# Optimization experiments

Measured on AMD Instinct MI355X. Metric: run time of the kernel, lower is better.

## Reference

```python
"""Hybrid streaming-encoder residual block (parallel head groups, Hymba-style).

One trunk layer:
  h  = x + W_out [ DiffAttn(group A heads) ; ConformerConv(group B channels) ]( RMSNorm(x) )
  y  = h + SwiGLU( RMSNorm(h) )
A single combined input projection produces the q/k/v columns of the
differential-attention head group and the GLU pointwise columns of the
Conformer-convolution channel group; both group outputs are concatenated and
passed through a single output projection (which also serves as the final
pointwise projection of the convolution module).

Inputs:  x (BATCH, SEQ, D_MODEL) float32, per-layer weights stacked on a leading DEPTH axis.
Output:  (BATCH, SEQ, D_MODEL)
"""
import math
import jax, jax.numpy as jnp
from jax import lax
import numpy as np

D_MODEL = 2048
BATCH = 4
SEQ = 8192
DEPTH = 1

CHUNK = 64
Q_BLOCK = 128
ATT_HEADS = 4
ATT_HEAD_DIM = 128
ATT_V_DIM = 2 * ATT_HEAD_DIM
ATT_WIDTH = ATT_HEADS * ATT_V_DIM
ROPE_THETA = 10000.0
CONV_CH = D_MODEL - ATT_WIDTH
CONV_WIDTH = 31
QK_COLS = ATT_HEADS * 2 * ATT_HEAD_DIM
IN_COLS = 2 * QK_COLS + ATT_WIDTH + 2 * CONV_CH
MIX_WIDTH = ATT_WIDTH + CONV_CH
FFN_HIDDEN = int(math.ceil(8 * D_MODEL / 3 / 256) * 256)
EPS = 1e-6
LN_EPS = 1e-5


def rms_norm(x, g, eps=EPS):
    xf = x.astype(jnp.float32)
    y = xf * lax.rsqrt(jnp.mean(xf * xf, axis=-1, keepdims=True) + eps)
    return (y * g.astype(jnp.float32)).astype(x.dtype)


def layer_norm(x, g, b, eps=LN_EPS):
    xf = x.astype(jnp.float32)
    mu = jnp.mean(xf, axis=-1, keepdims=True)
    var = jnp.mean(jnp.square(xf - mu), axis=-1, keepdims=True)
    y = (xf - mu) * lax.rsqrt(var + eps)
    return (y * g.astype(jnp.float32) + b.astype(jnp.float32)).astype(x.dtype)


def rope_tables(seq, dim):
    inv_freq = ROPE_THETA ** (-jnp.arange(0, dim, 2, dtype=jnp.float32) / dim)
    ang = jnp.arange(seq, dtype=jnp.float32)[:, None] * inv_freq[None, :]
    ang = jnp.concatenate([ang, ang], axis=-1)
    return jnp.cos(ang), jnp.sin(ang)


def apply_rope(t, cos, sin):
    half = t.shape[-1] // 2
    t1, t2 = t[..., :half], t[..., half:]
    rot = jnp.concatenate([-t2, t1], axis=-1)
    c = cos[None, :, None, None, :].astype(t.dtype)
    s = sin[None, :, None, None, :].astype(t.dtype)
    return t * c + rot * s


def diff_attention(q, k, v, lam):
    """q,k: (B,S,H,2,d) ; v: (B,S,H,E) ; lam: scalar. Block-causal chunk mask."""
    B, S, H, _, d = q.shape
    E = v.shape[-1]
    nb = S // Q_BLOCK
    scale = 1.0 / math.sqrt(d)
    qb = q.reshape(B, nb, Q_BLOCK, H, 2, d).transpose(1, 0, 2, 3, 4, 5)
    key_chunk = jnp.arange(S) // CHUNK

    def one_block(args):
        q_blk, i = args
        q_chunk = (i * Q_BLOCK + jnp.arange(Q_BLOCK)) // CHUNK
        s = jnp.einsum('bqhcd,bkhcd->bhcqk', q_blk, k).astype(jnp.float32) * scale
        mask = key_chunk[None, :] <= q_chunk[:, None]
        s = jnp.where(mask[None, None, None], s, -jnp.inf)
        p = jax.nn.softmax(s, axis=-1)
        w = p[:, :, 0] - lam * p[:, :, 1]
        return jnp.einsum('bhqk,bkhe->bqhe', w.astype(v.dtype), v)

    out = lax.map(one_block, (qb, jnp.arange(nb)))
    return out.transpose(1, 0, 2, 3, 4).reshape(B, S, H, E)


def causal_depthwise_conv(u, w, b):
    y = lax.conv_general_dilated(
        u, w.astype(u.dtype), window_strides=(1,), padding=[(CONV_WIDTH - 1, 0)],
        dimension_numbers=('NWC', 'WIO', 'NWC'), feature_group_count=u.shape[-1])
    return y + b.astype(u.dtype)


def setup_inputs(seed: int = 0) -> dict:
    key = jax.random.key(seed)
    ks = jax.random.split(key, 20)
    f32 = jnp.float32
    L = DEPTH
    d = ATT_HEAD_DIM
    nrm = lambda k, shape, s: jax.random.normal(k, shape, f32) * s
    return {
        "x": jax.random.normal(ks[0], (BATCH, SEQ, D_MODEL), f32),
        "norm1_g": 1.0 + nrm(ks[1], (L, D_MODEL), 0.02),
        "w_in": nrm(ks[2], (L, D_MODEL, IN_COLS), D_MODEL ** -0.5),
        "q_norm_g": 1.0 + nrm(ks[3], (L, d), 0.02),
        "k_norm_g": 1.0 + nrm(ks[4], (L, d), 0.02),
        "lambda_q1": nrm(ks[5], (L, d), 0.1),
        "lambda_k1": nrm(ks[6], (L, d), 0.1),
        "lambda_q2": nrm(ks[7], (L, d), 0.1),
        "lambda_k2": nrm(ks[8], (L, d), 0.1),
        "subln_g": 1.0 + nrm(ks[9], (L, ATT_V_DIM), 0.02),
        "conv_w": nrm(ks[10], (L, CONV_WIDTH, 1, CONV_CH), CONV_WIDTH ** -0.5),
        "conv_b": nrm(ks[11], (L, CONV_CH), 0.02),
        "conv_ln_g": 1.0 + nrm(ks[12], (L, CONV_CH), 0.02),
        "conv_ln_b": nrm(ks[13], (L, CONV_CH), 0.02),
        "w_out": nrm(ks[14], (L, MIX_WIDTH, D_MODEL), MIX_WIDTH ** -0.5),
        "norm2_g": 1.0 + nrm(ks[15], (L, D_MODEL), 0.02),
        "w_gate": nrm(ks[16], (L, D_MODEL, FFN_HIDDEN), D_MODEL ** -0.5),
        "w_up": nrm(ks[17], (L, D_MODEL, FFN_HIDDEN), D_MODEL ** -0.5),
        "w_down": nrm(ks[18], (L, FFN_HIDDEN, D_MODEL), FFN_HIDDEN ** -0.5),
    }


def reference(x, norm1_g, w_in, q_norm_g, k_norm_g, lambda_q1, lambda_k1,
              lambda_q2, lambda_k2, subln_g, conv_w, conv_b, conv_ln_g,
              conv_ln_b, w_out, norm2_g, w_gate, w_up, w_down):
    B, S, D = x.shape
    H, d = ATT_HEADS, ATT_HEAD_DIM
    cos, sin = rope_tables(S, d)
    h = x
    for l in range(DEPTH):
        lambda_init = 0.8 - 0.6 * math.exp(-0.3 * l)
        xn = rms_norm(h, norm1_g[l])
        proj = jnp.einsum('bsd,dn->bsn', xn, w_in[l].astype(xn.dtype))
        q, k, v, ga, gg = jnp.split(
            proj, np.cumsum([QK_COLS, QK_COLS, ATT_WIDTH, CONV_CH]).tolist(), axis=-1)
        q = q.reshape(B, S, H, 2, d)
        k = k.reshape(B, S, H, 2, d)
        v = v.reshape(B, S, H, ATT_V_DIM)
        q = apply_rope(rms_norm(q, q_norm_g[l]), cos, sin)
        k = apply_rope(rms_norm(k, k_norm_g[l]), cos, sin)
        lam = (jnp.exp(jnp.sum(lambda_q1[l].astype(jnp.float32) * lambda_k1[l].astype(jnp.float32)))
               - jnp.exp(jnp.sum(lambda_q2[l].astype(jnp.float32) * lambda_k2[l].astype(jnp.float32)))
               + lambda_init)
        att = diff_attention(q, k, v, lam)
        att = rms_norm(att, subln_g[l]) * (1.0 - lambda_init)
        att = att.reshape(B, S, ATT_WIDTH)
        u = ga * jax.nn.sigmoid(gg)
        u = causal_depthwise_conv(u, conv_w[l], conv_b[l])
        u = jax.nn.silu(layer_norm(u, conv_ln_g[l], conv_ln_b[l]))
        mixed = jnp.concatenate([att, u], axis=-1)
        h = h + jnp.einsum('bsm,md->bsd', mixed, w_out[l].astype(mixed.dtype))
        hn = rms_norm(h, norm2_g[l])
        a = jnp.einsum('bsd,df->bsf', hn, w_gate[l].astype(hn.dtype))
        bu = jnp.einsum('bsd,df->bsf', hn, w_up[l].astype(hn.dtype))
        h = h + jnp.einsum('bsf,fd->bsd', jax.nn.silu(a) * bu, w_down[l].astype(hn.dtype))
    return h
```

## Files before the change

### kernel.hip

```cpp
#include <hip/hip_runtime.h>
#include <hip/hip_cooperative_groups.h>
#include <cstdio>
#include <cstdint>
namespace pg8 {
#define PG8_LAS __attribute__((address_space(3)))
typedef unsigned short bf16_t;
typedef short bf16x8 __attribute__((ext_vector_type(8)));
typedef float f32x4 __attribute__((ext_vector_type(4)));
typedef unsigned u32x4 __attribute__((ext_vector_type(4)));
constexpr int BM = 256, BK = 64, HALF = 128, HTB = HALF * BK * 2  , STAGE_BYTES = 8 * HTB, NXCD = 8, WGM = 8;

__host__ __device__ __forceinline__ int lds_byte(int r, int c) { const int st = (r >> 4) * 2 + (c >> 5), rr = r & 15, cc = c & 31, ob = rr * 64 + cc * 2; return st * 1024 + (ob ^ (((ob >> 9) & 1) << 5)); }
__host__ __device__ __forceinline__ void stage_rc(int b, int& R, int& C) { const int st = b / 1024, sb = b % 1024, swz = sb ^ (((sb >> 9) & 1) << 5); R = (st >> 1) * 16 + swz / 64; C = (st & 1) * 32 + (swz % 64) / 2; }
__host__ __device__ __forceinline__ int perm32(int rho) { const int n = rho >> 4, i = rho & 15; return 8 * (i >> 2) + 4 * n + (i & 3); }

struct Unit { int pm, pn; };
struct Gemm { const bf16_t* A; const bf16_t* Bt; int M, N, K; };

struct StaticOrder {
    int nM, nN, nwg, G, c, rep;
    __host__ __device__ void init(int M, int N, int G_, int c_) { nM = M / BM; nN = N / BM; nwg = nM * nN; G = G_; c = c_; rep = 1; }
    __host__ __device__ bool next(int i, Unit& u) const {
        if (rep > 1) { const int cnt = (nwg - c + G - 1) / G; if (i >= cnt * rep) return false; i = i % cnt; }
        const long L = (long)i * G + c; if (L >= nwg) return false;
// ... 39 lines not shown
};
struct EpiPlain {
    static constexpr bool PERM = true, AFTER_DRAIN = false;
    bf16_t* O; int ldc;
    __device__ __forceinline__ void operator()(const f32x4 (&acc)[2][2][4][2], const Unit& u, int wr, int wc, int fr, int fq) const {
        const int row0 = u.pm * BM + wr * 64 + fr; bf16_t* base = O + u.pn * BM + wc * 32 + 8 * fq;
#pragma unroll
        for (int ai = 0; ai < 2; ++ai)
#pragma unroll
            for (int m = 0; m < 4; ++m) { bf16_t* rowp = base + (size_t)(row0 + ai * HALF + m * 16) * ldc;
#pragma unroll
                for (int bj = 0; bj < 2; ++bj) *(u32x4*)(rowp + bj * HALF) = pack8(acc[ai][bj][m][0], acc[ai][bj][m][1]); }
    }
};
struct EpiSwiGLU {
    static constexpr bool PERM = true, AFTER_DRAIN = false;
    bf16_t* O; int ldc;
    __device__ __forceinline__ void operator()(const f32x4 (&acc)[2][2][4][2], const Unit& u, int wr, int wc, int fr, int fq) const {
        const int row0 = u.pm * BM + wr * 64 + fr; bf16_t* base = O + u.pn * 128 + wc * 32 + 8 * fq;
#pragma unroll
        for (int ai = 0; ai < 2; ++ai)
#pragma unroll
            for (int m = 0; m < 4; ++m) { bf16_t* rowp = base + (size_t)(row0 + ai * HALF + m * 16) * ldc;
                f32x4 v[2];
#pragma unroll
                for (int n = 0; n < 2; ++n) { const f32x4 a = acc[ai][0][m][n], b = acc[ai][1][m][n];
                    v[n] = (f32x4){a[0] * sigmoid_fast(a[0]) * b[0], a[1] * sigmoid_fast(a[1]) * b[1], a[2] * sigmoid_fast(a[2]) * b[2], a[3] * sigmoid_fast(a[3]) * b[3]}; }
                *(u32x4*)rowp = pack8(v[0], v[1]); }
    }
};
struct EpiSwiGLUN {
    static constexpr bool PERM = true, AFTER_DRAIN = false;
    bf16_t* O; int ldc; const float* rss;
    __device__ __forceinline__ void operator()(const f32x4 (&acc)[2][2][4][2], const Unit& u, int wr, int wc, int fr, int fq) const {
        const int row0 = u.pm * BM + wr * 64 + fr; bf16_t* base = O + u.pn * 128 + wc * 32 + 8 * fq;
#pragma unroll
        for (int ai = 0; ai < 2; ++ai)
#pragma unroll
            for (int m = 0; m < 4; ++m) { const int row = row0 + ai * HALF + m * 16; bf16_t* rowp = base + (size_t)row * ldc;
                const f32x4 p0 = *(const f32x4*)(rss + (size_t)row * 8), p1 = *(const f32x4*)(rss + (size_t)row * 8 + 4);
                const float rs = 1.0f / sqrtf((((p0[0] + p0[1]) + (p0[2] + p0[3])) + ((p1[0] + p1[1]) + (p1[2] + p1[3]))) * (1.0f / 2048.0f) + 1e-6f);
                f32x4 v[2];
#pragma unroll
                for (int n = 0; n < 2; ++n) { const f32x4 a = acc[ai][0][m][n] * rs, b = acc[ai][1][m][n] * rs;
                    v[n] = (f32x4){a[0] * sigmoid_fast(a[0]) * b[0], a[1] * sigmoid_fast(a[1]) * b[1], a[2] * sigmoid_fast(a[2]) * b[2], a[3] * sigmoid_fast(a[3]) * b[3]}; }
                *(u32x4*)rowp = pack8(v[0], v[1]); }
    }
};
struct EpiSwiGLUR {
    static constexpr bool PERM = true, AFTER_DRAIN = false;
    bf16_t* O; int ldc; const float* rsv;
    __device__ __forceinline__ void operator()(const f32x4 (&acc)[2][2][4][2], const Unit& u, int wr, int wc, int fr, int fq) const {
        const int row0 = u.pm * BM + wr * 64 + fr; bf16_t* base = O + u.pn * 128 + wc * 32 + 8 * fq;
        float rs8[8];
#pragma unroll
        for (int i = 0; i < 8; ++i) rs8[i] = rsv[row0 + (i >> 2) * HALF + (i & 3) * 16];
#pragma unroll
        for (int ai = 0; ai < 2; ++ai)
#pragma unroll
            for (int m = 0; m < 4; ++m) { const int row = row0 + ai * HALF + m * 16; bf16_t* rowp = base + (size_t)row * ldc; const float rs = rs8[ai * 4 + m];
                f32x4 v[2];
#pragma unroll
                for (int n = 0; n < 2; ++n) { const f32x4 a = acc[ai][0][m][n] * rs, b = acc[ai][1][m][n] * rs;
                    v[n] = (f32x4){a[0] * sigmoid_fast(a[0]) * b[0], a[1] * sigmoid_fast(a[1]) * b[1], a[2] * sigmoid_fast(a[2]) * b[2], a[3] * sigmoid_fast(a[3]) * b[3]}; }
                *(u32x4*)rowp = pack8(v[0], v[1]); }
    }
};
struct EpiResNorm {
    static constexpr bool PERM = false, AFTER_DRAIN = false;
    const float* base; float* out; bf16_t* hb; float* rss; int ldc; PG8_LAS float* red;
    __device__ __forceinline__ void operator()(const f32x4 (&acc)[2][2][4][2], const Unit& u, int wr, int wc, int fr, int fq) const {
        const int row0 = u.pm * BM + wr * 64 + fr, col0 = u.pn * BM + wc * 32 + 4 * fq;
#pragma unroll
        for (int ai = 0; ai < 2; ++ai)
#pragma unroll
            for (int m = 0; m < 4; ++m) { const int row = row0 + ai * HALF + m * 16; const size_t off = (size_t)row * ldc + col0; float ss = 0.f;
#pragma unroll
                for (int bj = 0; bj < 2; ++bj)
#pragma unroll
                    for (int n = 0; n < 2; ++n) { const f32x4 h = *(const f32x4*)(base + off + bj * HALF + n * 16) + acc[ai][bj][m][n];
                        *(f32x4*)(out + off + bj * HALF + n * 16) = h; ss += (h[0] * h[0] + h[1] * h[1]) + (h[2] * h[2] + h[3] * h[3]);
                        unsigned long long w = (unsigned long long)cvt_pk_bf16(h[0], h[1]) | ((unsigned long long)cvt_pk_bf16(h[2], h[3]) << 32);
                        *(unsigned long long*)(hb + off + bj * HALF + n * 16) = w; }
                ss += __shfl_xor(ss, 16); ss += __shfl_xor(ss, 32);
                if (fq == 0) red[(ai * HALF + wr * 64 + m * 16 + fr) * 4 + wc] = ss; }
        asm volatile("s_waitcnt lgkmcnt(0)" ::: "memory"); __builtin_amdgcn_s_barrier(); asm volatile("" ::: "memory");
        { const int t = threadIdx.x; if (t < 256) { const f32x4 p = *(const PG8_LAS f32x4*)(red + t * 4); rss[(size_t)(u.pm * BM + t) * 8 + u.pn] = (p[0] + p[1]) + (p[2] + p[3]); } }
        asm volatile("s_waitcnt lgkmcnt(0)" ::: "memory"); __builtin_amdgcn_s_barrier(); asm volatile("" ::: "memory");
    }
};
struct EpiRes {
    static constexpr bool PERM = false, AFTER_DRAIN = false;
    const float* base; float* out; int ldc;
    __device__ __forceinline__ void operator()(const f32x4 (&acc)[2][2][4][2], const Unit& u, int wr, int wc, int fr, int fq) const {
        const int row0 = u.pm * BM + wr * 64 + fr, col0 = u.pn * BM + wc * 32 + 4 * fq;
#pragma unroll
        for (int ai = 0; ai < 2; ++ai)
#pragma unroll
            for (int m = 0; m < 4; ++m) { const size_t off = (size_t)(row0 + ai * HALF + m * 16) * ldc + col0;
#pragma unroll
                for (int bj = 0; bj < 2; ++bj)
#pragma unroll
                    for (int n = 0; n < 2; ++n) { const f32x4 b = *(const f32x4*)(base + off + bj * HALF + n * 16); *(f32x4*)(out + off + bj * HALF + n * 16) = b + acc[ai][bj][m][n]; } }
    }
};
template <class Epi, class Sched, bool ALIGN_EPI = false, bool SP2 = false>
__device__ __forceinline__ void gemm_phase(PG8_LAS unsigned char* lds, const Gemm g, const Sched& S, const Epi& E) {
    const int tid = threadIdx.x, wid = __builtin_amdgcn_readfirstlane(tid >> 6), lane = tid & 63, wr = wid >> 2, wc = wid & 3, fr = lane & 15, fq = lane >> 4;
    const int K = g.K, nt = K / BK;
    unsigned voffA[2], voffB[2];
#pragma unroll
    for (int i = 0; i < 2; ++i) { int R, C; stage_rc(tid * 16 + i * 8192, R, C); const int Rb = Epi::PERM ? ((R & ~31) + perm32(R & 31)) : R;
        voffA[i] = (unsigned)(R * K + C) * 2u; voffB[i] = (unsigned)(Rb * K + C) * 2u; }
    const size_t kstep = (size_t)(BK * 2);
    const size_t hstep = (size_t)HALF * K * 2;
    const size_t tstep = 2 * hstep;
    const unsigned ldsw = (unsigned)wid * 1024u;
    const int aoff = lds_byte(wr * 64 + fr, fq * 8), boff = lds_byte(wc * 32 + fr, fq * 8);
#define PG8_SA(b, h) (((b) * 2 + (h)) * HTB)
#define PG8_SB(b, h) ((4 + (b) * 2 + (h)) * HTB)
#define PG8_STAGE(bufoff, gbase, voff) do { _Pragma("unroll") for (int _i = 0; _i < 2; ++_i) \
        __builtin_amdgcn_global_load_lds((const unsigned*)((const char*)(gbase) + (voff)[_i]), (PG8_LAS unsigned*)(lds + (bufoff) + ldsw + _i * 8192), 16, 0, 0); } while (0)
#define PG8_LDA(dst, b, h) do { _Pragma("unroll") for (int m = 0; m < 4; ++m) _Pragma("unroll") for (int k = 0; k < 2; ++k) dst[m][k] = *(const PG8_LAS bf16x8*)(lds + PG8_SA(b, h) + aoff + m * 2048 + k * 1024); } while (0)
#define PG8_LDB(dst, b, h) do { _Pragma("unroll") for (int n = 0; n < 2; ++n) _Pragma("unroll") for (int k = 0; k < 2; ++k) dst[n][k] = *(const PG8_LAS bf16x8*)(lds + PG8_SB(b, h) + boff + n * 2048 + k * 1024); } while (0)
#define PG8_MMA(ai, bj, At, Bt) do { __builtin_amdgcn_s_setprio(1); _Pragma("unroll") for (int m = 0; m < 4; ++m) _Pragma("unroll") for (int n = 0; n < 2; ++n) _Pragma("unroll") for (int k = 0; k < 2; ++k) \
        acc[ai][bj][m][n] = __builtin_amdgcn_mfma_f32_16x16x32_bf16(Bt[n][k], At[m][k], acc[ai][bj][m][n], 0, 0, 0); __builtin_amdgcn_s_setprio(0); } while (0)
#define PG8_WAIT_V(n) asm volatile("s_waitcnt vmcnt(" #n ")" ::: "memory")
#define PG8_WAIT_L(n) asm volatile("s_waitcnt lgkmcnt(" #n ")" ::: "memory")
#define PG8_BAR __builtin_amdgcn_s_barrier()
#define PG8_SCHED __builtin_amdgcn_sched_barrier(0)
    Unit cur, nxt; int ui = 0;
    if (!S.next(0, cur)) return;
    f32x4 acc[2][2][4][2];
#pragma unroll
    for (int a = 0; a < 2; ++a)
#pragma unroll
        for (int b = 0; b < 2; ++b)
#pragma unroll
            for (int m = 0; m < 4; ++m)
#pragma unroll
                for (int n = 0; n < 2; ++n) acc[a][b][m][n] = (f32x4){0.f, 0.f, 0.f, 0.f};
    bf16x8 At[4][2], B0[2][2], B1[2][2];
    const char* cA = (const char*)g.A + (size_t)cur.pm * tstep; const char* cB = (const char*)g.Bt + (size_t)cur.pn * tstep;
    S.a_ready(cur);
    if constexpr (SP2) {
        PG8_STAGE(PG8_SB(0, 0), cB, voffB); PG8_STAGE(PG8_SB(0, 1), cB + hstep, voffB); PG8_STAGE(PG8_SA(0, 0), cA, voffA); PG8_STAGE(PG8_SA(0, 1), cA + hstep, voffA);
        if (wr == 1) PG8_BAR;
        PG8_WAIT_V(2); PG8_BAR;
        PG8_STAGE(PG8_SB(1, 0), cB + kstep, voffB); PG8_STAGE(PG8_SA(1, 0), cA + kstep, voffA); PG8_STAGE(PG8_SB(1, 1), cB + hstep + kstep, voffB);
        PG8_WAIT_V(6); PG8_BAR;
    } else {
        PG8_STAGE(PG8_SB(0, 0), cB, voffB); PG8_STAGE(PG8_SA(0, 0), cA, voffA); PG8_STAGE(PG8_SB(0, 1), cB + hstep, voffB); PG8_STAGE(PG8_SA(0, 1), cA + hstep, voffA);
        if (wr == 1) PG8_BAR;
        PG8_WAIT_V(4); PG8_BAR;
        PG8_STAGE(PG8_SB(1, 0), cB + kstep, voffB); PG8_STAGE(PG8_SA(1, 0), cA + kstep, voffA); PG8_STAGE(PG8_SB(1, 1), cB + hstep + kstep, voffB);
        PG8_WAIT_V(6); PG8_BAR;
    }
    for (;;) {
        const bool has_next = S.next(ui + 1, nxt);
        const char* nA = has_next ? (const char*)g.A + (size_t)nxt.pm * tstep : cA; const char* nB = has_next ? (const char*)g.Bt + (size_t)nxt.pn * tstep : cB;
        for (int t = 0; t < nt; t += 2) {
            const bool last = (t == nt - 2);
            const char* a1 = cA + (size_t)(t + 1) * kstep;
            const char* a2 = last ? nA : cA + (size_t)(t + 2) * kstep; const char* b2 = last ? nB : cB + (size_t)(t + 2) * kstep;
            const char* a3 = a2 + kstep; const char* b3 = b2 + kstep;
            if (last && has_next) S.a_ready(nxt);
            if constexpr (SP2) {
            PG8_LDB(B0, 0, 0); PG8_LDB(B1, 0, 1); PG8_SCHED; PG8_LDA(At, 0, 0); PG8_STAGE(PG8_SA(1, 1), a1 + hstep, voffA);
            PG8_WAIT_V(8); PG8_WAIT_L(0); PG8_BAR; PG8_MMA(0, 0, At, B0); PG8_MMA(0, 1, At, B1); PG8_BAR; PG8_SCHED;
            PG8_LDA(At, 0, 1); PG8_STAGE(PG8_SB(0, 0), b2, voffB); PG8_STAGE(PG8_SB(0, 1), b2 + hstep, voffB); PG8_STAGE(PG8_SA(0, 0), a2, voffA);
            PG8_WAIT_V(8); PG8_WAIT_L(0); PG8_BAR; PG8_MMA(1, 0, At, B0); PG8_MMA(1, 1, At, B1); PG8_BAR; PG8_SCHED;
            PG8_LDB(B0, 1, 0); PG8_LDB(B1, 1, 1); PG8_SCHED; PG8_LDA(At, 1, 0); PG8_STAGE(PG8_SA(0, 1), a2 + hstep, voffA);
            PG8_WAIT_V(8); PG8_WAIT_L(0); PG8_BAR; PG8_MMA(0, 0, At, B0); PG8_MMA(0, 1, At, B1); PG8_BAR; PG8_SCHED;
            PG8_LDA(At, 1, 1); PG8_STAGE(PG8_SB(1, 0), b3, voffB); PG8_STAGE(PG8_SB(1, 1), b3 + hstep, voffB); PG8_STAGE(PG8_SA(1, 0), a3, voffA);
            PG8_WAIT_V(8); PG8_WAIT_L(0); PG8_BAR; PG8_MMA(1, 0, At, B0); PG8_MMA(1, 1, At, B1); PG8_BAR; PG8_SCHED;
            } else {
            PG8_LDB(B0, 0, 0); PG8_SCHED; PG8_LDA(At, 0, 0); PG8_STAGE(PG8_SA(1, 1), a1 + hstep, voffA);
            PG8_WAIT_L(8); PG8_BAR; PG8_WAIT_L(0); PG8_MMA(0, 0, At, B0); PG8_BAR; PG8_SCHED;
            PG8_LDB(B1, 0, 1); PG8_STAGE(PG8_SB(0, 0), b2, voffB);
            PG8_BAR; PG8_WAIT_L(0); PG8_MMA(0, 1, At, B1); PG8_BAR;
            PG8_LDA(At, 0, 1); PG8_STAGE(PG8_SA(0, 0), a2, voffA);
            PG8_BAR; PG8_WAIT_L(0); PG8_MMA(1, 0, At, B0); PG8_BAR; PG8_SCHED;
            PG8_STAGE(PG8_SB(0, 1), b2 + hstep, voffB);
            PG8_WAIT_V(6); PG8_BAR; PG8_MMA(1, 1, At, B1); PG8_BAR;
            PG8_LDB(B0, 1, 0); PG8_SCHED; PG8_LDA(At, 1, 0); PG8_STAGE(PG8_SA(0, 1), a2 + hstep, voffA);
            PG8_WAIT_L(8); PG8_BAR; PG8_WAIT_L(0); PG8_MMA(0, 0, At, B0); PG8_BAR; PG8_SCHED;
            PG8_LDB(B1, 1, 1); PG8_STAGE(PG8_SB(1, 0), b3, voffB);
            PG8_BAR; PG8_WAIT_L(0); PG8_MMA(0, 1, At, B1); PG8_BAR;
            PG8_LDA(At, 1, 1); PG8_STAGE(PG8_SA(1, 0), a3, voffA);
            PG8_BAR; PG8_WAIT_L(0); PG8_MMA(1, 0, At, B0); PG8_BAR; PG8_SCHED;
            PG8_STAGE(PG8_SB(1, 1), b3 + hstep, voffB);
            PG8_WAIT_V(6); PG8_BAR; PG8_MMA(1, 1, At, B1); PG8_BAR;
            }
        }
        if constexpr (ALIGN_EPI) { if (wr == 0) PG8_BAR; }
        if constexpr (!Epi::AFTER_DRAIN) { E(acc, cur, wr, wc, fr, fq); S.done(cur); }
        if (!has_next) break;
#pragma unroll
        for (int a = 0; a < 2; ++a)
#pragma unroll
            for (int b = 0; b < 2; ++b)
#pragma unroll
                for (int m = 0; m < 4; ++m)
#pragma unroll
                    for (int n = 0; n < 2; ++n) acc[a][b][m][n] = (f32x4){0.f, 0.f, 0.f, 0.f};
        cur = nxt; cA = nA; cB = nB; ++ui;
        if constexpr (ALIGN_EPI) { if (wr == 1) PG8_BAR; }
    }
    PG8_WAIT_V(0);
    if constexpr (!ALIGN_EPI) { if (wr == 0) PG8_BAR; }
    PG8_BAR;
    if constexpr (Epi::AFTER_DRAIN) { E.fused(acc, cur, wr, wc, fr, fq, lds, wid, lane); S.done(cur); }
#undef PG8_SA
#undef PG8_SB
#undef PG8_STAGE
#undef PG8_LDA
#undef PG8_LDB
#undef PG8_MMA
#undef PG8_WAIT_V
#undef PG8_WAIT_L
#undef PG8_BAR
#undef PG8_SCHED
}
}
constexpr int BATCH = 4, SEQ = 8192, DM = 2048, M_TOK = BATCH * SEQ;
constexpr int NHEAD = 4, HD = 128, VD = 256, ATT_W = 1024, CONV_CH = 1024, CONV_W = 31, IN_COLS = 5120, FFN = 5632;
constexpr float EPS_RMS = 1e-6f, EPS_LN = 1e-5f, LAMBDA_INIT = 0.2f;
constexpr float QSCALE = 0.08838834764831845f * 1.4426950408889634f;
constexpr int NTHREADS = 512, NWAVES = 8;

constexpr size_t MiB = 1u << 20;
constexpr size_t WS_COS = 1 * MiB, WS_SIN = 3 * MiB;
constexpr size_t WS_WIN = 8 * MiB;
constexpr size_t WS_WV = 24 * MiB;
constexpr size_t WS_WOUT = 28 * MiB;
constexpr size_t WS_WGU = 36 * MiB;
constexpr size_t WS_WDN = 80 * MiB;
constexpr size_t WS_XN = 104 * MiB;
constexpr size_t WS_Q = 232 * MiB, WS_K = 296 * MiB, WS_VT = 360 * MiB, WS_U = 424 * MiB, WS_MIX = 488 * MiB;
constexpr size_t WS_ACT = 232 * MiB;
constexpr size_t WS_END = 616 * MiB;

#define LAS __attribute__((address_space(3)))
typedef unsigned short bf16;
typedef unsigned v4u __attribute__((ext_vector_type(4)));
typedef unsigned v2u __attribute__((ext_vector_type(2)));
typedef float f32x4 __attribute__((ext_vector_type(4)));
typedef float f32x2 __attribute__((ext_vector_type(2)));
typedef short bf16x8 __attribute__((ext_vector_type(8)));
typedef float f32x16 __attribute__((ext_vector_type(16)));
constexpr int LDS_BYTES = 131072 + 4096 + 64;
constexpr int MISC_OFF = 131072, BARST_OFF = 131072 + 4096;
constexpr size_t WS_BAR = 0, BAR_ZERO_BYTES = 16384;

__device__ __forceinline__ unsigned f2bf(float f) { unsigned u = __builtin_bit_cast(unsigned, f); return (u + 0x7fffu + ((u >> 16) & 1u)) >> 16; }
__device__ __forceinline__ unsigned pk2(float lo, float hi) { return pg8::cvt_pk_bf16(lo, hi); }
__device__ __forceinline__ float bflo(unsigned w) { return __builtin_bit_cast(float, w << 16); }
__device__ __forceinline__ float bfhi(unsigned w) { return __builtin_bit_cast(float, w & 0xffff0000u); }
__device__ __forceinline__ float wave_sum(float v) {
#pragma unroll
    for (int o = 1; o < 64; o <<= 1) v += __shfl_xor(v, o);
    return v;
}
__device__ __forceinline__ float wave_max(float v) {
#pragma unroll
    for (int o = 1; o < 64; o <<= 1) v = fmaxf(v, __shfl_xor(v, o));
    return v;
}
#define LDS_WAIT() asm volatile("s_waitcnt lgkmcnt(0)" ::: "memory")

__device__ __forceinline__ void transpose_item(const float* W, int K, int N, int k0, int n0, bf16* dst, const float* kscale, LAS unsigned char* scr, int lane) {
    const int r = lane >> 4, c = lane & 15;
    f32x4 v[16];
#pragma unroll
    for (int j = 0; j < 8; ++j)
#pragma unroll
        for (int p = 0; p < 2; ++p) v[2 * j + p] = *(const f32x4*)(W + (size_t)(k0 + 8 * j + 2 * r + p) * N + n0 + 4 * c);
#pragma unroll
    for (int j = 0; j < 8; ++j) { const int k = 8 * j + 2 * r; float s0 = 1.0f, s1 = 1.0f; if (kscale) { const f32x2 sc = *(const f32x2*)(kscale + k0 + k); s0 = sc.x; s1 = sc.y; }
#pragma unroll
        for (int i = 0; i < 4; ++i) { const int n = 4 * c + i; *(LAS unsigned*)(scr + n * 128 + ((j ^ (c & 7)) << 4) + 4 * r) = pk2(v[2 * j][i] * s0, v[2 * j + 1][i] * s1); } }
    LDS_WAIT(); asm volatile("" ::: "memory");
    const int rr = lane >> 3, cc = lane & 7;
#pragma unroll
    for (int j = 0; j < 8; ++j) { const int n = 8 * j + rr; const v4u o = *(const LAS v4u*)(scr + n * 128 + ((cc ^ ((n >> 2) & 7)) << 4)); *(v4u*)(dst + (size_t)n * K + k0 + 8 * cc) = o; }
    LDS_WAIT(); asm volatile("" ::: "memory");
}
__device__ __forceinline__ void rms_load_gain(const float* g, f32x4 (&gg)[8], int lane) {
#pragma unroll
    for (int j = 0; j < 8; ++j) gg[j] = *(const f32x4*)(g + 256 * j + 8 * (lane & 31) + 4 * (lane >> 5));
}
__device__ __forceinline__ void rms_row_to_bf16(const float* xrow, const f32x4 (&gg)[8], bf16* orow, int lane) {
    const int lo = lane & 31, hi = lane >> 5;
    const f32x4* xr = (const f32x4*)xrow + 2 * lo + hi;
    f32x4 v[8]; float s = 0.f;
#pragma unroll
    for (int j = 0; j < 8; ++j) { v[j] = xr[64 * j]; s += (v[j].x * v[j].x + v[j].y * v[j].y) + (v[j].z * v[j].z + v[j].w * v[j].w); }
    const float rinv = 1.0f / sqrtf(wave_sum(s) * (1.f / DM) + EPS_RMS);
#pragma unroll
    for (int i = 0; i < 4; ++i) { v2u wa, wb;
        { const f32x4 x = v[2 * i], g = gg[2 * i]; wa.x = pk2(x.x * rinv * g.x, x.y * rinv * g.y); wa.y = pk2(x.z * rinv * g.z, x.w * rinv * g.w); }
        { const f32x4 x = v[2 * i + 1], g = gg[2 * i + 1]; wb.x = pk2(x.x * rinv * g.x, x.y * rinv * g.y); wb.y = pk2(x.z * rinv * g.z, x.w * rinv * g.w); }
        const auto rx = __builtin_amdgcn_permlane32_swap(wa.x, wb.x, false, false);
        const auto ry = __builtin_amdgcn_permlane32_swap(wa.y, wb.y, false, false);
        v4u w16; w16.x = rx[0]; w16.y = ry[0]; w16.z = rx[1]; w16.w = ry[1];
        *(v4u*)(orow + 256 * (2 * i + hi) + 8 * lo) = w16; }
}

struct Ptrs {
    const float *x, *norm1_g, *w_in, *q_norm_g, *k_norm_g, *lq1, *lk1, *lq2, *lk2, *subln_g, *conv_w, *conv_b, *conv_ln_g, *conv_ln_b, *w_out, *norm2_g, *w_gate, *w_up, *w_down;
    float* out;
    bf16 *Wt_in, *Wt_v, *Wt_out, *Wt_gu, *Wt_dn, *XN, *Q, *K, *VT, *U, *MIX, *ACT;
    float *COS, *SIN;
};

__device__ __forceinline__ void p0_prologue(const Ptrs& P, LAS unsigned char* lds, int gw, int NGW, int wave, int lane) {
    LAS unsigned char* scr = lds + wave * 16384;
    constexpr int I_IN = 32 * 80, I_OUT = 32 * 32, I_G = 32 * 88, I_D = 88 * 32;
    constexpr int NITEMS = I_IN + I_OUT + 2 * I_G + I_D;
    for (int it = gw; it < NITEMS; it += NGW) {
        int r = it;
        if (r < I_IN) { const int kb = r / 80, n0 = (r % 80) * 64; bf16* dst;
            if (n0 < 2048) dst = P.Wt_in + (size_t)n0 * DM;
            else if (n0 < 3072) dst = P.Wt_v + (size_t)(n0 - 2048) * DM;
            else if (n0 < 4096) { const int ch = n0 - 3072; dst = P.Wt_in + (size_t)(2048 + (ch >> 7) * 256 + (ch & 127)) * DM; }
            else { const int ch = n0 - 4096; dst = P.Wt_in + (size_t)(2048 + (ch >> 7) * 256 + 128 + (ch & 127)) * DM; }
            transpose_item(P.w_in, DM, IN_COLS, kb * 64, n0, dst, nullptr, scr, lane); continue; }
        r -= I_IN;
        if (r < I_OUT) { const int kb = r / 32, n0 = (r % 32) * 64; transpose_item(P.w_out, DM, DM, kb * 64, n0, P.Wt_out + (size_t)n0 * DM, nullptr, scr, lane); continue; }
        r -= I_OUT;
        if (r < I_G) { const int kb = r / 88, n0 = (r % 88) * 64; transpose_item(P.w_gate, DM, FFN, kb * 64, n0, P.Wt_gu + (size_t)((n0 >> 7) * 256 + (n0 & 127)) * DM, nullptr, scr, lane); continue; }
        r -= I_G;
        if (r < I_G) { const int kb = r / 88, n0 = (r % 88) * 64; transpose_item(P.w_up, DM, FFN, kb * 64, n0, P.Wt_gu + (size_t)((n0 >> 7) * 256 + 128 + (n0 & 127)) * DM, nullptr, scr, lane); continue; }
        r -= I_G;
        { const int kb = r / 32, n0 = (r % 32) * 64; transpose_item(P.w_down, FFN, DM, kb * 64, n0, P.Wt_dn + (size_t)n0 * FFN, nullptr, scr, lane); }
    }
    { f32x4 gg[8]; rms_load_gain(P.norm1_g, gg, lane);
      for (int m = gw; m < M_TOK; m += NGW) rms_row_to_bf16(P.x + (size_t)m * DM, gg, P.XN + (size_t)m * DM, lane); }
    for (int i = gw * 64 + lane; i < SEQ * 64; i += NGW * 64) {
        const int pos = i >> 6, j = i & 63;
        const float inv = (float)exp2(-(double)j * (13.287712379549449 / 64.0));
        const float ang = (float)pos * inv;
        double rev = (double)ang * 0.15915494309189535; rev -= rint(rev);
        const float fr = (float)rev;
        P.COS[i] = __builtin_amdgcn_cosf(fr); P.SIN[i] = __builtin_amdgcn_sinf(fr);
    }
}

__device__ __forceinline__ void p2_qk_norm_rope(const Ptrs& P, int gw, int NGW, int lane) {
    const int sub = lane & 7, grp = lane >> 3;
    f32x4 gq[4], gk[4];
#pragma unroll
    for (int i = 0; i < 4; ++i) { const int o = sub * 8 + (i & 1) * 4 + (i >> 1) * 64; gq[i] = *(const f32x4*)(P.q_norm_g + o); gk[i] = *(const f32x4*)(P.k_norm_g + o); }
    for (int row = gw; row < M_TOK; row += NGW) {
        bf16* pq = P.Q + (size_t)row * 1024 + grp * 128 + sub * 8; bf16* pk = P.K + (size_t)row * 1024 + grp * 128 + sub * 8;
        const v4u q1 = *(const v4u*)pq, q2 = *(const v4u*)(pq + 64), k1 = *(const v4u*)pk, k2 = *(const v4u*)(pk + 64);
        const int pos = row & (SEQ - 1);
        const f32x4 c0 = *(const f32x4*)(P.COS + pos * 64 + sub * 8), c1 = *(const f32x4*)(P.COS + pos * 64 + sub * 8 + 4);
        const f32x4 s0 = *(const f32x4*)(P.SIN + pos * 64 + sub * 8), s1 = *(const f32x4*)(P.SIN + pos * 64 + sub * 8 + 4);
#pragma unroll
        for (int which = 0; which < 2; ++which) {
            const v4u r1 = which ? k1 : q1, r2 = which ? k2 : q2;
            float t1[8], t2[8];
#pragma unroll
            for (int j = 0; j < 4; ++j) { t1[2 * j] = bflo(r1[j]); t1[2 * j + 1] = bfhi(r1[j]); t2[2 * j] = bflo(r2[j]); t2[2 * j + 1] = bfhi(r2[j]); }
            float ss = 0.f;
#pragma unroll
            for (int j = 0; j < 8; ++j) ss += t1[j] * t1[j] + t2[j] * t2[j];
            ss += __shfl_xor(ss, 1); ss += __shfl_xor(ss, 2); ss += __shfl_xor(ss, 4);
            const float rinv = (1.0f / sqrtf(ss * (1.f / HD) + EPS_RMS)) * (which ? 1.0f : QSCALE);
            float o1[8], o2[8];
#pragma unroll
            for (int j = 0; j < 8; ++j) {
                const float cc = j < 4 ? c0[j & 3] : c1[j & 3], sn = j < 4 ? s0[j & 3] : s1[j & 3];
                const float ga = which ? (j < 4 ? gk[0][j & 3] : gk[1][j & 3]) : (j < 4 ? gq[0][j & 3] : gq[1][j & 3]);
                const float gb = which ? (j < 4 ? gk[2][j & 3] : gk[3][j & 3]) : (j < 4 ? gq[2][j & 3] : gq[3][j & 3]);
                const float n1 = t1[j] * rinv * ga, n2 = t2[j] * rinv * gb;
                o1[j] = n1 * cc - n2 * sn; o2[j] = n2 * cc + n1 * sn;
            }
            v4u w1, w2;
#pragma unroll
            for (int j = 0; j < 4; ++j) { w1[j] = pk2(o1[2 * j], o1[2 * j + 1]); w2[j] = pk2(o2[2 * j], o2[2 * j + 1]); }
            bf16* p = which ? pk : pq;
            *(v4u*)p = w1; *(v4u*)(p + 64) = w2;
        }
    }
}

__device__ __forceinline__ void glds16c(const void* sbase, unsigned voff, unsigned lds_dst) {
    unsigned keep;
    asm volatile("s_mov_b32 %0, m0\n\ts_mov_b32 m0, %3\n\ts_nop 0\n\tglobal_load_lds_dwordx4 %1, %2\n\ts_mov_b32 m0, %0" : "=&s"(keep) : "v"(voff), "s"(sbase), "s"(lds_dst) : "memory");
}
#define CBAR() do { LDS_WAIT(); asm volatile("" ::: "memory"); __builtin_amdgcn_s_barrier(); asm volatile("" ::: "memory"); } while (0)
#define CONV_ISSUE(item_) do { const int row0_ = (item_) * 16, s0_ = row0_ & (SEQ - 1); \
        _Pragma("nounroll") for (int k_ = 0; k_ < 12; ++k_) { const int p_ = wave + 8 * k_; if (p_ < 92) { const int r_ = p_ >> 1; const int rr_ = (s0_ - 30 + r_ < 0) ? 30 : r_; \
            glds16c((const char*)P.U + ((size_t)(row0_ - 30 + rr_) * 2048 + (size_t)(p_ & 1) * 1024), (unsigned)lane * 16u, lds0 + (unsigned)p_ * 1024u); } } } while (0)
__device__ __forceinline__ void p3_conv(const Ptrs& P, LAS unsigned char* lds, int first, int stride, int tid, int wave, int lane) {
    const int ch = 2 * tid;
    constexpr int NITEMS = M_TOK / 16, OT_OFF = 94208;
    f32x2 w[CONV_W];
#pragma unroll
    for (int k = 0; k < CONV_W; ++k) w[k] = *(const f32x2*)(P.conv_w + k * CONV_CH + ch);
    const f32x2 cb = *(const f32x2*)(P.conv_b + ch), lg = *(const f32x2*)(P.conv_ln_g + ch), lb = *(const f32x2*)(P.conv_ln_b + ch);
    LAS float* red = (LAS float*)(lds + MISC_OFF);
    LAS float* stat = red + 256;
    int bpi[6];
#pragma unroll
    for (int k = 0; k < 6; ++k) bpi[k] = (lane ^ (1 << k)) << 2;
    const unsigned lds0 = (unsigned)__builtin_amdgcn_readfirstlane((int)(unsigned)(uintptr_t)lds);
    asm volatile("s_waitcnt vmcnt(0)" ::: "memory");
#pragma unroll
    for (int k = 0; k < CONV_W; ++k) asm volatile("" : "+v"(w[k]));
    if (first < NITEMS) CONV_ISSUE(first);
    for (int item = first; item < NITEMS; item += stride) {
        const int row0 = item * 16, s0 = row0 & (SEQ - 1);
        asm volatile("s_waitcnt vmcnt(0)" ::: "memory");
// ... 183 lines not shown
#define XB_XSUB(j)  (1280 + 64 * (j))
#define XB_XGEN(j)  (2304 + 64 * (j))
#define XB_TOP      3328
#define XB_TOPGEN   3392
#define XCD_BAR_WORDS 3456
#define XB_SPIN_CAP (1u << 18)

__device__ __forceinline__ unsigned xb_ld(unsigned* p)              { return __hip_atomic_load(p, __ATOMIC_RELAXED, __HIP_MEMORY_SCOPE_AGENT); }
__device__ __forceinline__ unsigned xb_add(unsigned* p, unsigned v) { return __hip_atomic_fetch_add(p, v, __ATOMIC_RELAXED, __HIP_MEMORY_SCOPE_AGENT); }
__device__ __forceinline__ unsigned xb_xcc_id() { return (unsigned)__builtin_amdgcn_s_getreg((3 << 11) | 20) & 0xFu; }
#define XB_SPIN(cond, bar) do { unsigned _sp = 0; while (cond) { __builtin_amdgcn_s_sleep(1); \
    if ((++_sp & 255u) == 0u) { if (xb_ld(&(bar)[XB_TMO])) break; if (_sp > XB_SPIN_CAP) { atomicAdd(&(bar)[XB_TMO], 1u); break; } } } } while (0)

struct XcdBarrier {
    unsigned* bar; unsigned x;
    volatile LAS unsigned* st;
};

__device__ __forceinline__ XcdBarrier xcd_barrier_post(unsigned* bar, volatile LAS unsigned* st) {
    XcdBarrier b; b.bar = bar; b.x = xb_xcc_id(); b.st = st;
    if (threadIdx.x == 0) (void)xb_add(&bar[XB_XCNT(b.x)], 1u);
    return b;
}
__device__ __forceinline__ void xcd_barrier_complete(unsigned* bar, unsigned x, unsigned& nloc, unsigned& nx) {
    const unsigned G = gridDim.x * gridDim.y * gridDim.z;
    unsigned sum, cnt, mine, sp = 0u;
    for (;;) {
        sum = 0u; cnt = 0u; mine = 0u;
#pragma unroll
        for (unsigned j = 0; j < 16; ++j) { const unsigned c = xb_ld(&bar[XB_XCNT(j)]); sum += c; cnt += (c > 0u) ? 1u : 0u; mine = (j == x) ? c : mine; }
        if (sum == G) break;
        __builtin_amdgcn_s_sleep(1);
        if ((++sp & 255u) == 0u) { if (xb_ld(&bar[XB_TMO])) break; if (sp > XB_SPIN_CAP) { atomicAdd(&bar[XB_TMO], 1u); break; } }
    }
    nloc = mine > 0u ? mine : 1u; nx = cnt > 0u ? cnt : 1u;
}

__device__ __forceinline__ void xcd_barrier(const XcdBarrier& b) {
    asm volatile("s_waitcnt vmcnt(0)" ::: "memory");
    __syncthreads();
    if (threadIdx.x == 0) {
        unsigned* bar = b.bar;
        __builtin_amdgcn_s_waitcnt(0);
        unsigned nloc = b.st[0], nx = b.st[1];
        if (nloc == 0u) { xcd_barrier_complete(bar, b.x, nloc, nx); b.st[0] = nloc; b.st[1] = nx; }
        const unsigned old = xb_add(&bar[XB_XSUB(b.x)], 1u);
        const unsigned gen = old / nloc;
        if (old + 1u == (gen + 1u) * nloc) {
            __builtin_amdgcn_fence(__ATOMIC_RELEASE, "agent");
            asm volatile("s_waitcnt vmcnt(0)" ::: "memory");
            const unsigned og = xb_add(&bar[XB_TOP], 1u);
            const unsigned tg = og / nx;
            if (og + 1u == (tg + 1u) * nx) xb_add(&bar[XB_TOPGEN], 1u);
            else XB_SPIN(xb_ld(&bar[XB_TOPGEN]) == tg, bar);
            __builtin_amdgcn_fence(__ATOMIC_ACQUIRE, "agent");
            xb_add(&bar[XB_XGEN(b.x)], 1u);
            asm volatile("s_waitcnt vmcnt(0)" ::: "memory");
        } else {
            XB_SPIN(xb_ld(&bar[XB_XGEN(b.x)]) == gen, bar);
            __builtin_amdgcn_fence(__ATOMIC_ACQUIRE, "agent");
            asm volatile("s_waitcnt vmcnt(0)" ::: "memory");
        }
    }
    __syncthreads();
}

struct Args { const float* in[19]; float* out; unsigned char* ws; int ph_lo, ph_hi; };
constexpr int N_PHASES = 8;

__global__ void __launch_bounds__(NTHREADS) mega_fwd(Args args) {
    extern __shared__ __attribute__((aligned(16))) unsigned char lds_raw[];
    LAS unsigned char* lds = (LAS unsigned char*)lds_raw;
    const int tid = threadIdx.x, lane = tid & 63, wave = __builtin_amdgcn_readfirstlane(tid >> 6);
    const int G = gridDim.x, bx = blockIdx.x;
    const int vcu = (G % 8 == 0) ? (bx % 8) * (G / 8) + bx / 8 : bx;
    const int gw = vcu * NWAVES + wave, NGW = G * NWAVES;
    unsigned char* ws = args.ws;
#define MAKE_P() Ptrs P; { unsigned char* w_ = args.ws; asm volatile("" : "+s"(w_)); \
    P.x = args.in[0]; P.norm1_g = args.in[1]; P.w_in = args.in[2]; P.q_norm_g = args.in[3]; P.k_norm_g = args.in[4]; P.lq1 = args.in[5]; P.lk1 = args.in[6]; P.lq2 = args.in[7]; P.lk2 = args.in[8]; \
    P.subln_g = args.in[9]; P.conv_w = args.in[10]; P.conv_b = args.in[11]; P.conv_ln_g = args.in[12]; P.conv_ln_b = args.in[13]; P.w_out = args.in[14]; P.norm2_g = args.in[15]; \
    P.w_gate = args.in[16]; P.w_up = args.in[17]; P.w_down = args.in[18]; P.out = args.out; \
    P.Wt_in = (bf16*)(w_ + WS_WIN); P.Wt_v = (bf16*)(w_ + WS_WV); P.Wt_out = (bf16*)(w_ + WS_WOUT); P.Wt_gu = (bf16*)(w_ + WS_WGU); P.Wt_dn = (bf16*)(w_ + WS_WDN); \
    P.XN = (bf16*)(w_ + WS_XN); P.Q = (bf16*)(w_ + WS_Q); P.K = (bf16*)(w_ + WS_K); P.VT = (bf16*)(w_ + WS_VT); P.U = (bf16*)(w_ + WS_U); P.MIX = (bf16*)(w_ + WS_MIX); P.ACT = (bf16*)(w_ + WS_ACT); \
    P.COS = (float*)(w_ + WS_COS); P.SIN = (float*)(w_ + WS_SIN); }
    const int lo = args.ph_lo, hi = args.ph_hi;
    if (tid < 2) ((volatile LAS unsigned*)(lds + BARST_OFF))[tid] = 0u;
    __syncthreads();
    XcdBarrier gbar = xcd_barrier_post((unsigned*)(ws + WS_BAR), (volatile LAS unsigned*)(lds + BARST_OFF));
#ifndef PHASE_MASK
#define PHASE_MASK 0xff
#endif
#define IN(k) (((PHASE_MASK >> (k)) & 1) && lo <= (k) && (k) < hi)
#ifndef REP3
#define REP3 1
#endif
#ifndef REP6
#define REP6 1
#endif
#ifndef REP1
#define REP1 1
#endif
#define SEAM(k) do { if (IN(k) && IN((k) + 1)) { if (args.ph_hi > 1000) cooperative_groups::this_grid().sync(); else xcd_barrier(gbar); } } while (0)

    if (IN(0)) { MAKE_P(); p0_prologue(P, lds, gw, NGW, wave, lane); }
    SEAM(0);
    if (IN(1)) {
        MAKE_P();
        { pg8::Gemm g{P.XN, P.Wt_in, M_TOK, 4096, DM}; pg8::StaticOrder S; S.init(M_TOK, 4096, G, bx); S.rep = REP1; pg8::EpiProj E{P.Q, P.K, P.U};
          pg8::gemm_phase<pg8::EpiProj, pg8::StaticOrder, true, true>(lds, g, S, E); }
        { pg8::Gemm g{P.Wt_v, P.XN, 1024, M_TOK, DM}; pg8::StaticOrder S; S.init(1024, M_TOK, G, bx); pg8::EpiPlain E{P.VT, M_TOK};
          pg8::gemm_phase<pg8::EpiPlain, pg8::StaticOrder, true, true>(lds, g, S, E); }
    }
    SEAM(1);
    if (IN(2)) { MAKE_P(); p2_qk_norm_rope(P, gw, NGW, lane); }
    SEAM(2);
    if (IN(3)) {
        MAKE_P();
#ifndef NO_CONV
        p3_conv(P, lds, bx, G, tid, wave, lane);
#endif
        float lam, negMb;
        { const float a = P.lq1[lane] * P.lk1[lane] + P.lq1[lane + 64] * P.lk1[lane + 64], c = P.lq2[lane] * P.lk2[lane] + P.lq2[lane + 64] * P.lk2[lane + 64];
          lam = expf(wave_sum(a)) - expf(wave_sum(c)) + LAMBDA_INIT;
          const float gq = wave_max(fmaxf(fabsf(P.q_norm_g[lane]), fabsf(P.q_norm_g[lane + 64]))), gk = wave_max(fmaxf(fabsf(P.k_norm_g[lane]), fabsf(P.k_norm_g[lane + 64])));
          negMb = -(gq * gk * 11.313708498984761f * 1.4426950408889634f * 1.01f);
          lam = __builtin_bit_cast(float, __builtin_amdgcn_readfirstlane(__builtin_bit_cast(int, lam))); negMb = __builtin_bit_cast(float, __builtin_amdgcn_readfirstlane(__builtin_bit_cast(int, negMb))); }
#ifndef NO_ATT
        if (tid < 64) *(LAS f32x4*)(lds + MISC_OFF + 3072 + tid * 16) = *(const f32x4*)(P.subln_g + tid * 4);
        __syncthreads();
        for (int item = vcu; item < 512; item += G) {
            const int bh = item >> 5, pair = item & 31;
            for (int half = 0; half < 2 * REP3; ++half)
                att::attn_block(lds, P, bh >> 2, bh & 3, (half & 1) ? pair : 63 - pair, negMb, lam, tid, wave, lane);
        }
#endif
    }
    SEAM(3);
    if (IN(4)) { MAKE_P(); pg8::Gemm g{P.MIX, P.Wt_out, M_TOK, DM, DM}; pg8::StaticOrder S; S.init(M_TOK, DM, G, bx); pg8::EpiRes E{P.x, P.out, DM};
        pg8::gemm_phase<pg8::EpiRes, pg8::StaticOrder, true, true>(lds, g, S, E); }
    SEAM(4);
    if (IN(5)) { MAKE_P(); f32x4 gg[8]; rms_load_gain(P.norm2_g, gg, lane); for (int m = gw; m < M_TOK; m += NGW) rms_row_to_bf16(P.out + (size_t)m * DM, gg, P.XN + (size_t)m * DM, lane); }
    SEAM(5);
    if (IN(6)) { MAKE_P(); pg8::Gemm g{P.XN, P.Wt_gu, M_TOK, 2 * FFN, DM}; pg8::StaticOrder S; S.init(M_TOK, 2 * FFN, G, bx); S.rep = REP6; pg8::EpiSwiGLU E{P.ACT, FFN};
        pg8::gemm_phase<pg8::EpiSwiGLU, pg8::StaticOrder, true, true>(lds, g, S, E); }
    SEAM(6);
    if (IN(7)) { MAKE_P(); pg8::Gemm g{P.ACT, P.Wt_dn, M_TOK, DM, FFN}; pg8::StaticOrder S; S.init(M_TOK, DM, G, bx); pg8::EpiRes E{P.out, P.out, DM};
        pg8::gemm_phase<pg8::EpiRes, pg8::StaticOrder, true, true>(lds, g, S, E); }
#undef IN
#undef SEAM
}

#ifndef MK_MULTI
#define MK_MULTI 0
#endif
extern "C" void kernel_launch(void* const* d_in, const int* in_sizes, int n_in, void* d_out, int out_size, void* d_ws, size_t ws_size, hipStream_t stream) {
    static int grid = 0;
    if (grid == 0) {
        if (n_in != 19 || ws_size < WS_END) { fprintf(stderr, "kernel_launch: unexpected n_in %d / ws %zu\n", n_in, ws_size); grid = -1; return; }
        int dev = 0, cus = 0, per_cu = 0;
        hipGetDevice(&dev); hipDeviceGetAttribute(&cus, hipDeviceAttributeMultiprocessorCount, dev);
        if (hipFuncSetAttribute((const void*)mega_fwd, hipFuncAttributeMaxDynamicSharedMemorySize, LDS_BYTES) != hipSuccess) { fprintf(stderr, "kernel_launch: hipFuncSetAttribute failed\n"); }
        if (hipOccupancyMaxActiveBlocksPerMultiprocessor(&per_cu, (const void*)mega_fwd, NTHREADS, LDS_BYTES) != hipSuccess || per_cu < 1) { fprintf(stderr, "kernel_launch: occupancy query says %d\n", per_cu); per_cu = 1; }
        (void)hipGetLastError();
        grid = cus * per_cu;
        fprintf(stderr, "kernel_launch: grid %d (cus %d x %d)\n", grid, cus, per_cu);
    }
    if (grid < 0) return;
    if (hipMemsetAsync((char*)d_ws + WS_BAR, 0, BAR_ZERO_BYTES, stream) != hipSuccess) { fprintf(stderr, "kernel_launch: hipMemsetAsync failed\n"); return; }
    Args a{};
    for (int i = 0; i < 19; ++i) a.in[i] = (const float*)d_in[i];
    a.out = (float*)d_out; a.ws = (unsigned char*)d_ws;
#if MK_MULTI
    for (int ph = 0; ph < N_PHASES; ++ph) { a.ph_lo = ph; a.ph_hi = ph + 1; hipLaunchKernelGGL(mega_fwd, dim3(grid), dim3(NTHREADS), LDS_BYTES, stream, a); }
#else
    a.ph_lo = 0; a.ph_hi = N_PHASES;
    void* kargs[] = {(void*)&a};
    hipError_t e = hipLaunchCooperativeKernel((const void*)mega_fwd, dim3(grid), dim3(NTHREADS), kargs, LDS_BYTES, stream);
    if (e != hipSuccess) fprintf(stderr, "kernel_launch: cooperative launch failed: %s (grid %d)\n", hipGetErrorString(e), grid);
#endif
}
```

Measured before the change: 3.751 ms.

## Fuse second RMSNorm into out-proj epilogue and gate/up GEMM scaling

The output-projection epilogue now writes the residual h, a bf16 copy of h, and per-tile partial sums of squares. The norm2 gain is folded into the transposed gate/up weights. Phase 5 shrinks to a per-row reciprocal-RMS computation, and the SwiGLU epilogue scales the accumulators by that per-row factor. This drops a full extra read of the fp32 residual stream and the separate normalize pass, at the cost of a more complex epilogue and some rounding change from normalizing after the bf16 GEMM.

Result: no change. 3.713 ms (median of 2 runs) (-1.0%).

```diff
diff --git a/kernel.hip b/kernel.hip
--- a/kernel.hip
+++ b/kernel.hip
@@ -145,6 +145,55 @@
                         *(f32x4*)(out + off + bj * HALF + n * 16) = h; ss += (h[0] * h[0] + h[1] * h[1]) + (h[2] * h[2] + h[3] * h[3]);
                         unsigned long long w = (unsigned long long)cvt_pk_bf16(h[0], h[1]) | ((unsigned long long)cvt_pk_bf16(h[2], h[3]) << 32);
                         *(unsigned long long*)(hb + off + bj * HALF + n * 16) = w; }
+                ss += __shfl_xor(ss, 16); ss += __shfl_xor(ss, 32);
+                if (fq == 0) red[(ai * HALF + wr * 64 + m * 16 + fr) * 4 + wc] = ss; }
+        asm volatile("s_waitcnt lgkmcnt(0)" ::: "memory"); __builtin_amdgcn_s_barrier(); asm volatile("" ::: "memory");
+        { const int t = threadIdx.x; if (t < 256) { const f32x4 p = *(const PG8_LAS f32x4*)(red + t * 4); rss[(size_t)(u.pm * BM + t) * 8 + u.pn] = (p[0] + p[1]) + (p[2] + p[3]); } }
+        asm volatile("s_waitcnt lgkmcnt(0)" ::: "memory"); __builtin_amdgcn_s_barrier(); asm volatile("" ::: "memory");
+    }
+};
+struct OrderRs : StaticOrder {
+    const float* rsv; int wr_, lane_;
+    mutable float a0, a1, b0, b1; mutable int n_ready;
+    __device__ __forceinline__ void a_ready(const Unit& u) const {
+        const float* p = rsv + u.pm * BM + wr_ * 64 + lane_;
+        if (n_ready & 1) { b0 = p[0]; b1 = p[HALF]; } else { a0 = p[0]; a1 = p[HALF]; }
+        ++n_ready;
+    }
+};
+struct EpiSwiGLUP {
+    static constexpr bool PERM = true, AFTER_DRAIN = false;
+    bf16_t* O; int ldc; const OrderRs* S; mutable int n_done;
+    __device__ __forceinline__ void operator()(const f32x4 (&acc)[2][2][4][2], const Unit& u, int wr, int wc, int fr, int fq) const {
+        const int row0 = u.pm * BM + wr * 64 + fr; bf16_t* base = O + u.pn * 128 + wc * 32 + 8 * fq;
+        const bool par = (n_done & 1) != 0; ++n_done;
+        const float r0 = par ? S->b0 : S->a0, r1 = par ? S->b1 : S->a1;
+#pragma unroll
+        for (int ai = 0; ai < 2; ++ai)
+#pragma unroll
+            for (int m = 0; m < 4; ++m) { const int row = row0 + ai * HALF + m * 16; bf16_t* rowp = base + (size_t)row * ldc;
+                const float rs = __builtin_bit_cast(float, __builtin_amdgcn_ds_bpermute((m * 16 + fr) << 2, __builtin_bit_cast(int, ai ? r1 : r0)));
+                f32x4 v[2];
+#pragma unroll
+                for (int n = 0; n < 2; ++n) { const f32x4 a = acc[ai][0][m][n] * rs, b = acc[ai][1][m][n] * rs;
+                    v[n] = (f32x4){a[0] * sigmoid_fast(a[0]) * b[0], a[1] * sigmoid_fast(a[1]) * b[1], a[2] * sigmoid_fast(a[2]) * b[2], a[3] * sigmoid_fast(a[3]) * b[3]}; }
+                *(u32x4*)rowp = pack8(v[0], v[1]); }
+    }
+};
+struct EpiResNorm2 {
+    static constexpr bool PERM = true, AFTER_DRAIN = false;
+    const float* base; float* out; bf16_t* hb; float* rss; int ldc; PG8_LAS float* red;
+    __device__ __forceinline__ void operator()(const f32x4 (&acc)[2][2][4][2], const Unit& u, int wr, int wc, int fr, int fq) const {
+        const int row0 = u.pm * BM + wr * 64 + fr, col0 = u.pn * BM + wc * 32 + 8 * fq;
+#pragma unroll
+        for (int ai = 0; ai < 2; ++ai)
+#pragma unroll
+            for (int m = 0; m < 4; ++m) { const int row = row0 + ai * HALF + m * 16; const size_t off = (size_t)row * ldc + col0; float ss = 0.f;
+#pragma unroll
+                for (int bj = 0; bj < 2; ++bj) { const f32x4 h0 = *(const f32x4*)(base + off + bj * HALF) + acc[ai][bj][m][0], h1 = *(const f32x4*)(base + off + bj * HALF + 4) + acc[ai][bj][m][1];
+                    *(f32x4*)(out + off + bj * HALF) = h0; *(f32x4*)(out + off + bj * HALF + 4) = h1;
+                    ss += ((h0[0] * h0[0] + h0[1] * h0[1]) + (h0[2] * h0[2] + h0[3] * h0[3])) + ((h1[0] * h1[0] + h1[1] * h1[1]) + (h1[2] * h1[2] + h1[3] * h1[3]));
+                    *(u32x4*)(hb + off + bj * HALF) = pack8(h0, h1); }
                 ss += __shfl_xor(ss, 16); ss += __shfl_xor(ss, 32);
                 if (fq == 0) red[(ai * HALF + wr * 64 + m * 16 + fr) * 4 + wc] = ss; }
         asm volatile("s_waitcnt lgkmcnt(0)" ::: "memory"); __builtin_amdgcn_s_barrier(); asm volatile("" ::: "memory");
@@ -293,7 +342,7 @@
 constexpr int NTHREADS = 512, NWAVES = 8;
 
 constexpr size_t MiB = 1u << 20;
-constexpr size_t WS_COS = 1 * MiB, WS_SIN = 3 * MiB;
+constexpr size_t WS_COS = 1 * MiB, WS_SIN = 3 * MiB, WS_RSS = 5 * MiB, WS_RS = 6 * MiB;
 constexpr size_t WS_WIN = 8 * MiB;
 constexpr size_t WS_WV = 24 * MiB;
 constexpr size_t WS_WOUT = 28 * MiB;
@@ -374,7 +423,7 @@
     const float *x, *norm1_g, *w_in, *q_norm_g, *k_norm_g, *lq1, *lk1, *lq2, *lk2, *subln_g, *conv_w, *conv_b, *conv_ln_g, *conv_ln_b, *w_out, *norm2_g, *w_gate, *w_up, *w_down;
     float* out;
     bf16 *Wt_in, *Wt_v, *Wt_out, *Wt_gu, *Wt_dn, *XN, *Q, *K, *VT, *U, *MIX, *ACT;
-    float *COS, *SIN;
+    float *COS, *SIN, *RSS, *RS;
 };
 
 __device__ __forceinline__ void p0_prologue(const Ptrs& P, LAS unsigned char* lds, int gw, int NGW, int wave, int lane) {
@@ -392,9 +441,9 @@
         r -= I_IN;
         if (r < I_OUT) { const int kb = r / 32, n0 = (r % 32) * 64; transpose_item(P.w_out, DM, DM, kb * 64, n0, P.Wt_out + (size_t)n0 * DM, nullptr, scr, lane); continue; }
         r -= I_OUT;
-        if (r < I_G) { const int kb = r / 88, n0 = (r % 88) * 64; transpose_item(P.w_gate, DM, FFN, kb * 64, n0, P.Wt_gu + (size_t)((n0 >> 7) * 256 + (n0 & 127)) * DM, nullptr, scr, lane); continue; }
+        if (r < I_G) { const int kb = r / 88, n0 = (r % 88) * 64; transpose_item(P.w_gate, DM, FFN, kb * 64, n0, P.Wt_gu + (size_t)((n0 >> 7) * 256 + (n0 & 127)) * DM, P.norm2_g, scr, lane); continue; }
         r -= I_G;
-        if (r < I_G) { const int kb = r / 88, n0 = (r % 88) * 64; transpose_item(P.w_up, DM, FFN, kb * 64, n0, P.Wt_gu + (size_t)((n0 >> 7) * 256 + 128 + (n0 & 127)) * DM, nullptr, scr, lane); continue; }
+        if (r < I_G) { const int kb = r / 88, n0 = (r % 88) * 64; transpose_item(P.w_up, DM, FFN, kb * 64, n0, P.Wt_gu + (size_t)((n0 >> 7) * 256 + 128 + (n0 & 127)) * DM, P.norm2_g, scr, lane); continue; }
         r -= I_G;
         { const int kb = r / 32, n0 = (r % 32) * 64; transpose_item(P.w_down, FFN, DM, kb * 64, n0, P.Wt_dn + (size_t)n0 * FFN, nullptr, scr, lane); }
     }
@@ -744,7 +793,7 @@
     P.w_gate = args.in[16]; P.w_up = args.in[17]; P.w_down = args.in[18]; P.out = args.out; \
     P.Wt_in = (bf16*)(w_ + WS_WIN); P.Wt_v = (bf16*)(w_ + WS_WV); P.Wt_out = (bf16*)(w_ + WS_WOUT); P.Wt_gu = (bf16*)(w_ + WS_WGU); P.Wt_dn = (bf16*)(w_ + WS_WDN); \
     P.XN = (bf16*)(w_ + WS_XN); P.Q = (bf16*)(w_ + WS_Q); P.K = (bf16*)(w_ + WS_K); P.VT = (bf16*)(w_ + WS_VT); P.U = (bf16*)(w_ + WS_U); P.MIX = (bf16*)(w_ + WS_MIX); P.ACT = (bf16*)(w_ + WS_ACT); \
-    P.COS = (float*)(w_ + WS_COS); P.SIN = (float*)(w_ + WS_SIN); }
+    P.COS = (float*)(w_ + WS_COS); P.SIN = (float*)(w_ + WS_SIN); P.RSS = (float*)(w_ + WS_RSS); P.RS = (float*)(w_ + WS_RS); }
     const int lo = args.ph_lo, hi = args.ph_hi;
     if (tid < 2) ((volatile LAS unsigned*)(lds + BARST_OFF))[tid] = 0u;
     __syncthreads();
@@ -798,13 +847,15 @@
 #endif
     }
     SEAM(3);
-    if (IN(4)) { MAKE_P(); pg8::Gemm g{P.MIX, P.Wt_out, M_TOK, DM, DM}; pg8::StaticOrder S; S.init(M_TOK, DM, G, bx); pg8::EpiRes E{P.x, P.out, DM};
-        pg8::gemm_phase<pg8::EpiRes, pg8::StaticOrder, true, true>(lds, g, S, E); }
+    if (IN(4)) { MAKE_P(); pg8::Gemm g{P.MIX, P.Wt_out, M_TOK, DM, DM}; pg8::StaticOrder S; S.init(M_TOK, DM, G, bx); pg8::EpiResNorm2 E{P.x, P.out, P.XN, P.RSS, DM, (LAS float*)(lds + MISC_OFF)};
+        pg8::gemm_phase<pg8::EpiResNorm2, pg8::StaticOrder, true, true>(lds, g, S, E); }
     SEAM(4);
-    if (IN(5)) { MAKE_P(); f32x4 gg[8]; rms_load_gain(P.norm2_g, gg, lane); for (int m = gw; m < M_TOK; m += NGW) rms_row_to_bf16(P.out + (size_t)m * DM, gg, P.XN + (size_t)m * DM, lane); }
+    if (IN(5)) { MAKE_P(); const int i = (vcu * NWAVES + wave) * 64 + lane;
+        if (i < M_TOK) { const f32x4 p0 = *(const f32x4*)(P.RSS + (size_t)i * 8), p1 = *(const f32x4*)(P.RSS + (size_t)i * 8 + 4);
+            P.RS[i] = 1.0f / sqrtf((((p0[0] + p0[1]) + (p0[2] + p0[3])) + ((p1[0] + p1[1]) + (p1[2] + p1[3]))) * (1.0f / DM) + EPS_RMS); } }
     SEAM(5);
-    if (IN(6)) { MAKE_P(); pg8::Gemm g{P.XN, P.Wt_gu, M_TOK, 2 * FFN, DM}; pg8::StaticOrder S; S.init(M_TOK, 2 * FFN, G, bx); S.rep = REP6; pg8::EpiSwiGLU E{P.ACT, FFN};
-        pg8::gemm_phase<pg8::EpiSwiGLU, pg8::StaticOrder, true, true>(lds, g, S, E); }
+    if (IN(6)) { MAKE_P(); pg8::Gemm g{P.XN, P.Wt_gu, M_TOK, 2 * FFN, DM}; pg8::OrderRs S; S.init(M_TOK, 2 * FFN, G, bx); S.rsv = P.RS; S.wr_ = wave >> 2; S.lane_ = lane; S.a0 = S.a1 = S.b0 = S.b1 = 0.f; S.n_ready = 0; pg8::EpiSwiGLUP E{P.ACT, FFN, &S, 0};
+        pg8::gemm_phase<pg8::EpiSwiGLUP, pg8::OrderRs, true, true>(lds, g, S, E); }
     SEAM(6);
     if (IN(7)) { MAKE_P(); pg8::Gemm g{P.ACT, P.Wt_dn, M_TOK, DM, FFN}; pg8::StaticOrder S; S.init(M_TOK, DM, G, bx); pg8::EpiRes E{P.out, P.out, DM};
         pg8::gemm_phase<pg8::EpiRes, pg8::StaticOrder, true, true>(lds, g, S, E); }
```
